# Kernel optimization log

Hardware: AMD Instinct MI355X
Metric: run time of the kernel (lower is better)

Reference implementation:

```python
import math
import jax
import jax.numpy as jnp
from jax import lax

D_MODEL = 1024
BATCH = 4
SEQ = 8192
DEPTH = 2

GRID_W = 64
CTX_LEN = 256

RW_HEADS = 6
RW_HEAD_DIM = 64
RW_WIDTH = 384
RW_DECAY_LORA = 64
RW_AAA_LORA = 64
RW_GATE_LORA = 128
RW_GN_EPS = 64e-5

S5_GROUPS = 16
S5_GROUP_CH = 16
S5_WIDTH = 256
S5_STATE = 64
S5_DT_MIN = 1e-3
S5_DT_MAX = 1e-1

ML_HEADS = 4
ML_HEAD_DIM = 96
ML_WIDTH = 384
ML_CHUNK = 64
ML_EPS = 1e-5

D_FF = 2816
N_BRANCH = 3
N_MOD = 9
LN_EPS = 1e-5
DEEPNORM_ALPHA = (2.0 * DEPTH) ** 0.25
DEEPNORM_BETA = (8.0 * DEPTH) ** -0.25

CONV_COLS = 3 * RW_WIDTH + 2 * ML_WIDTH
IN_SPLITS = (CONV_COLS, ML_WIDTH, ML_WIDTH, 4 * ML_HEADS, S5_WIDTH, RW_DECAY_LORA, RW_AAA_LORA, RW_GATE_LORA, N_BRANCH * D_MODEL)
IN_WIDTH = CONV_COLS + 2 * ML_WIDTH + 4 * ML_HEADS + S5_WIDTH + RW_DECAY_LORA + RW_AAA_LORA + RW_GATE_LORA + N_BRANCH * D_MODEL


def _split(z, sizes):
    parts, start = [], 0
    for s in sizes:
        parts.append(z[..., start:start + s])
        start += s
    return parts


def _standardize(x, eps):
    xf = x.astype(jnp.float32)
    xc = xf - jnp.mean(xf, axis=-1, keepdims=True)
    return xc * lax.rsqrt(jnp.mean(xc * xc, axis=-1, keepdims=True) + eps)


def _post_norm(x, delta, g, b):
    y = _standardize(DEEPNORM_ALPHA * x + delta, LN_EPS) * g.astype(jnp.float32) + b.astype(jnp.float32)
    return y.astype(x.dtype)


def _modulation(cvec, w, b):
    m = jnp.dot(jax.nn.silu(cvec), w) + b
    return jnp.split(m[..., None, :], N_MOD, axis=-1)


def _swiglu(u, wg, wu, wd):
    return jnp.dot(jax.nn.silu(jnp.dot(u, wg)) * jnp.dot(u, wu), wd)


def _ffn_half(x, shift, scale, gate, wg, wu, wd, g, b):
    u = x * (1.0 + scale) + shift
    return _post_norm(x, 0.5 * gate * _swiglu(u, wg, wu, wd), g, b)


def _conv_grid(z, w):
    b, l, ch = z.shape
    rows = l // GRID_W
    y = lax.conv_general_dilated(z.reshape(b, rows, GRID_W, ch), w[:, :, None, :].astype(z.dtype),
                                 window_strides=(1, 1), padding='SAME',
                                 dimension_numbers=('NHWC', 'HWIO', 'NHWC'), feature_group_count=ch)
    return y.reshape(b, l, ch)


def _conv_seq(z, w):
    wr = w[1].astype(z.dtype)
    zp = jnp.pad(z, ((0, 0), (1, 1), (0, 0)))
    return zp[:, :-2] * wr[0] + zp[:, 1:-1] * wr[1] + zp[:, 2:] * wr[2]


def _rwkv7_scan(r, w, k, v, kk, a, s0, reverse):
    def step(s, inp):
        r_t, w_t, k_t, v_t, kk_t, a_t = inp
        sa = jnp.einsum('bhvk,bhk->bhv', s, kk_t)
        s = s * w_t[:, :, None, :] - sa[..., None] * (kk_t * a_t)[:, :, None, :] + v_t[..., None] * k_t[:, :, None, :]
        return s, jnp.einsum('bhvk,bhk->bhv', s, r_t)
    xs = tuple(jnp.moveaxis(t, 1, 0) for t in (r, w, k, v, kk, a))
    s_fin, ys = lax.scan(step, s0, xs, reverse=reverse)
    return jnp.moveaxis(ys, 0, 1), s_fin


def _rwkv7_branch(r, k, v, w_dn, a_dn, g_dn, p, init):
    b, l, _ = r.shape
    f32 = jnp.float32
    hd = lambda t: t.astype(f32).reshape(b, l, RW_HEADS, RW_HEAD_DIM)
    rh, vh = hd(r), hd(v)
    kk = hd(k * p['rw_k_k'])
    kk = kk * lax.rsqrt(jnp.maximum(jnp.sum(kk * kk, axis=-1, keepdims=True), 1e-24))
    g = jnp.dot(jax.nn.sigmoid(g_dn), p['rw_g_up'])
    r_k = p['rw_r_k'].astype(f32)
    y_sum, bonus, finals = None, None, []
    for d, rev in enumerate((False, True)):
        w_log = -jax.nn.softplus(-(p['rw_w0'][d] + jnp.dot(jnp.tanh(w_dn), p['rw_w_up'][d]))) - 0.5
        decay = jnp.exp(-jnp.exp(w_log.astype(f32)))
        a = jax.nn.sigmoid(p['rw_a0'][d] + jnp.dot(a_dn, p['rw_a_up'][d]))
        k_d = hd(k * (1.0 + (a - 1.0) * p['rw_k_a']))
        s0 = jnp.zeros((b, RW_HEADS, RW_HEAD_DIM, RW_HEAD_DIM), f32) if init is None else init[d]
        y_d, s_d = _rwkv7_scan(rh, hd(decay), k_d, vh, kk, hd(a), s0, rev)
        bonus_d = jnp.sum(rh * k_d * r_k, axis=-1, keepdims=True) * vh
        y_sum = y_d if y_sum is None else y_sum + y_d
        bonus = bonus_d if bonus is None else bonus + bonus_d
        finals.append(s_d)
    y = _standardize(y_sum, RW_GN_EPS).reshape(b, l, RW_WIDTH) * p['rw_gn_g'].astype(f32) + p['rw_gn_b'].astype(f32)
    y = (y + bonus.reshape(b, l, RW_WIDTH)) * g
    return y.astype(r.dtype), finals


def _diag_combine(e1, e2):
    a1, b1 = e1
    a2, b2 = e2
    return a1 * a2, a2 * b1 + b2


def _s5_direction(ug, a_re, a_im, log_dt, b_re, b_im, c_re, c_im, x0, reverse):
    f32 = jnp.float32
    lam = lax.complex(jnp.minimum(a_re.astype(f32), -1e-4), a_im.astype(f32))
    a_bar = jnp.exp(lam * jnp.exp(log_dt.astype(f32))[:, None])
    b_bar = ((a_bar - 1.0) / lam)[..., None] * lax.complex(b_re.astype(f32), b_im.astype(f32))
    bu = jnp.einsum('blgh,gnh->blgn', ug.astype(jnp.complex64), b_bar)
    if reverse:
        bu = bu[:, ::-1]
    if x0 is not None:
        bu = bu.at[:, 0].add(a_bar * x0)
    a_seq = jnp.broadcast_to(a_bar, (1,) + bu.shape[1:])
    _, xs = lax.associative_scan(_diag_combine, (a_seq, bu), axis=1)
    y = jnp.einsum('blgn,ghn->blgh', xs, lax.complex(c_re.astype(f32), c_im.astype(f32))).real
    if reverse:
        y = y[:, ::-1]
    return y, xs[:, -1]


def _s5_branch(u, p, init):
    b, l, _ = u.shape
    f32 = jnp.float32
    ug = u.astype(f32).reshape(b, l, S5_GROUPS, S5_GROUP_CH)
    y = ug * p['s5_d'].astype(f32).reshape(S5_GROUPS, S5_GROUP_CH)
    finals = []
    for d, rev in enumerate((False, True)):
        y_d, x_d = _s5_direction(ug, p['s5_a_re'][d], p['s5_a_im'][d], p['s5_log_dt'][d],
                                 p['s5_b_re'][d], p['s5_b_im'][d], p['s5_c_re'][d], p['s5_c_im'][d],
                                 None if init is None else init[d], rev)
        y = y + y_d
        finals.append(x_d)
    y = jax.nn.gelu(y.reshape(b, l, S5_WIDTH))
    y = y * jax.nn.sigmoid(jnp.dot(y, p['s5_glu_w'].astype(f32)) + p['s5_glu_b'].astype(f32))
    return y.astype(u.dtype), finals


def _mlstm_direction(q, k, v, ig, fg, state0, reverse):
    if reverse:
        q, k, v, ig, fg = (t[:, ::-1] for t in (q, k, v, ig, fg))
    b, l, h, dh = q.shape
    nc = l // ML_CHUNK

    def chunks(t):
        t = t.reshape((b, nc, ML_CHUNK) + t.shape[2:])
        return jnp.moveaxis(jnp.moveaxis(t, 1, 0), 3, 2)

    lower_tri = jnp.tril(jnp.ones((ML_CHUNK, ML_CHUNK), dtype=bool))

    def step(carry, inp):
        c_prev, n_prev, m_prev = carry
        qc, kc, vc, ic, fc = inp
        bcum = jnp.cumsum(fc, axis=-1)
        logd = jnp.where(lower_tri, bcum[..., :, None] - bcum[..., None, :] + ic[..., None, :], -jnp.inf)
        log_inter = bcum + m_prev[..., None]
        m = jnp.maximum(log_inter, jnp.max(logd, axis=-1))
        inter = jnp.exp(log_inter - m)
        s = jnp.einsum('bhjd,bhsd->bhjs', qc, kc) * jnp.exp(logd - m[..., None])
        num = inter[..., None] * jnp.einsum('bhvk,bhjk->bhjv', c_prev, qc) + jnp.einsum('bhjs,bhsv->bhjv', s, vc)
        den = inter * jnp.einsum('bhk,bhjk->bhj', n_prev, qc) + jnp.sum(s, axis=-1)
        hc = num / jnp.maximum(jnp.abs(den), jnp.exp(-m))[..., None]
        b_last = bcum[..., -1]
        log_w = b_last[..., None] - bcum + ic
        m_new = jnp.maximum(b_last + m_prev, jnp.max(log_w, axis=-1))
        wgt = jnp.exp(log_w - m_new[..., None])
        dec = jnp.exp(b_last + m_prev - m_new)
        c_new = dec[..., None, None] * c_prev + jnp.einsum('bhs,bhsv,bhsk->bhvk', wgt, vc, kc)
        n_new = dec[..., None] * n_prev + jnp.einsum('bhs,bhsk->bhk', wgt, kc)
        return (c_new, n_new, m_new), hc

    state, hs = lax.scan(step, state0, tuple(chunks(t) for t in (q, k, v, ig, fg)))
    hs = jnp.moveaxis(jnp.moveaxis(hs, 2, 3), 0, 1).reshape(b, l, h, dh)
    if reverse:
        hs = hs[:, ::-1]
    return hs, state


def _mlstm_branch(q, k, v, o, gl, p, init):
    b, l, _ = q.shape
    f32 = jnp.float32
    hd = lambda t: t.astype(f32).reshape(b, l, ML_HEADS, ML_HEAD_DIM)
    qh = hd(jax.nn.silu(q))
    kh = hd(jax.nn.silu(k)) * (ML_HEAD_DIM ** -0.5)
    vh = hd(v)
    gates = gl.astype(f32).reshape(b, l, 2, 2, ML_HEADS) + p['ml_gate_b'].astype(f32)
    h_sum, finals = None, []
    for d, rev in enumerate((False, True)):
        if init is None:
            s0 = (jnp.zeros((b, ML_HEADS, ML_HEAD_DIM, ML_HEAD_DIM), f32),
                  jnp.zeros((b, ML_HEADS, ML_HEAD_DIM), f32),
                  jnp.zeros((b, ML_HEADS), f32))
        else:
            s0 = init[d]
        h_d, s_d = _mlstm_direction(qh, kh, vh, gates[:, :, d, 0], jax.nn.log_sigmoid(gates[:, :, d, 1]), s0, rev)
# ... rest of the reference not shown
```

## Files before the change

kernel.hip:

```cpp
#include <hip/hip_runtime.h>
#include <hip/hip_cooperative_groups.h>
#include <cstdio>
namespace cg = cooperative_groups;

typedef unsigned short bf16_t;
typedef _Float16 hf;
typedef hf hf4 __attribute__((ext_vector_type(4)));
typedef hf hf8 __attribute__((ext_vector_type(8)));
typedef __attribute__((ext_vector_type(8))) short bf16x8;
typedef __attribute__((ext_vector_type(4))) float f32x4;
typedef unsigned int u32x4 __attribute__((ext_vector_type(4)));

#define M_LAT 32768
#define M_ALL 33792
#define NTHR 256
#define LDS_BYTES 73728
#define ALPHA 1.41421356237f

#define W_GU0 0
#define W_D0 5767168
#define W_GU1 8650752
#define W_D1 14417920
#define W_IN 17301504
#define W_WUP0 23740416
// ... 303 lines not shown
  }
}
__device__ __forceinline__ void ph_z_s5(const P& p, char* lds) {
  EPI_VARS
  float* Z = S5_Z(p);
  const int Mt = 264; const int ntile = Mt * 2;
  for (int it = 0;; ++it) {
    int tm, tn; if (!tile_map(it, Mt, 2, 2, tm, tn)) break; const int m0 = tm * 128;
    f32x4 acc[4][4]; ZERO_ACC(acc)
    gemm_main(p.U + (size_t)m0 * 1024, 1024, p.W + W_IN + (size_t)(2704 + tn * 128) * 1024, 1024, 1024, acc, lds);
    EPI_BEGIN(m0, tn * 128)
      Z[(size_t)row * 256 + col] = val;
    EPI_END
  }
}
__device__ __forceinline__ void ph_z_ml(const P& p, char* lds) {
  EPI_VARS
  hf* Z = ML_Z(p); float* GL = ML_GL(p);
  const int Mt = 264; const int ntile = Mt * 13;
  for (int it = 0;; ++it) {
    int tm, tn; if (!tile_map(it, Mt, 13, 13, tm, tn)) break; const int m0 = tm * 128;
    f32x4 acc[4][4]; ZERO_ACC(acc)
    gemm_main(p.U + (size_t)m0 * 1024, 1024, p.W + W_IN + (size_t)(1152 + tn * 128) * 1024, 1024, 1024, acc, lds);
    if (tn < 12) {
      EPI_BEGIN(m0, tn * 128)
        Z[(size_t)row * 1536 + col] = (hf)val;
      EPI_END
    } else {
      EPI_BEGIN(m0, 0)
        if (col < 16) GL[(size_t)row * 16 + col] = val;
      EPI_END
    }
  }
}

__device__ __forceinline__ void ph_conv(const P& p, int l, int which) {
  const int nch = which == 0 ? 144 : 96;
  const int ldin = which == 0 ? 1152 : 1536;
  const hf* Zin = which == 0 ? RW_ZRW(p) : ML_Z(p);
  const int cbase = which == 0 ? 0 : 1152;
  const float* cw = p.in[12] + (size_t)l * 9 * 1920;
  const size_t total = (size_t)M_ALL * nch;
  for (size_t idx = (size_t)blockIdx.x * NTHR + get_tid(); idx < (total + 63) / 64 * 64; idx += (size_t)gridDim.x * NTHR) {
    const bool act = idx < total;
    const int m = act ? (int)(idx / nch) : 0; const int ch = act ? (int)(idx % nch) : 0; const int c0 = ch * 8;
    float o[8];
#pragma unroll
    for (int i = 0; i < 8; ++i) o[i] = 0.f;
    if (m < M_LAT) {
      const int bb = m >> 13, tt = m & 8191, gr = tt >> 6, gc = tt & 63;
#pragma unroll
      for (int dr = -1; dr <= 1; ++dr)
#pragma unroll
        for (int dc = -1; dc <= 1; ++dc) {
          const int rr = gr + dr, cc = gc + dc;
          if (rr >= 0 && rr < 128 && cc >= 0 && cc < 64) {
            const int mm = (bb << 13) + rr * 64 + cc;
            hf8 z = *(const hf8*)(Zin + (size_t)mm * ldin + c0);
            const float* w = cw + ((dr + 1) * 3 + (dc + 1)) * 1920 + cbase + c0;
            float4 w0 = *(const float4*)w, w1 = *(const float4*)(w + 4);
            o[0] += (float)z[0] * w0.x; o[1] += (float)z[1] * w0.y; o[2] += (float)z[2] * w0.z; o[3] += (float)z[3] * w0.w;
            o[4] += (float)z[4] * w1.x; o[5] += (float)z[5] * w1.y; o[6] += (float)z[6] * w1.z; o[7] += (float)z[7] * w1.w;
          }
        }
    } else {
      const int tt = (m - M_LAT) & 255;
#pragma unroll
      for (int dc = -1; dc <= 1; ++dc) {
        const int t2 = tt + dc;
        if (t2 >= 0 && t2 < 256) {
          hf8 z = *(const hf8*)(Zin + (size_t)(m + dc) * ldin + c0);
          const float* w = cw + (3 + (dc + 1)) * 1920 + cbase + c0;
          float4 w0 = *(const float4*)w, w1 = *(const float4*)(w + 4);
          o[0] += (float)z[0] * w0.x; o[1] += (float)z[1] * w0.y; o[2] += (float)z[2] * w0.z; o[3] += (float)z[3] * w0.w;
          o[4] += (float)z[4] * w1.x; o[5] += (float)z[5] * w1.y; o[6] += (float)z[6] * w1.z; o[7] += (float)z[7] * w1.w;
        }
      }
    }
    if (which == 0) {
      const bool isk = act && (c0 >= 384) && (c0 < 768);
      float kkv[8]; float ss = 0.f;
      if (isk) {
        const float* kkw = p.in[18] + (size_t)l * 384 + (c0 - 384);
#pragma unroll
        for (int i = 0; i < 8; ++i) { kkv[i] = o[i] * kkw[i]; ss += kkv[i] * kkv[i]; }
      } else {
#pragma unroll
        for (int i = 0; i < 8; ++i) kkv[i] = 0.f;
      }
      ss += __shfl_xor(ss, 1); ss += __shfl_xor(ss, 2); ss += __shfl_xor(ss, 4);
      if (act) {
        hf8 ov;
#pragma unroll
        for (int i = 0; i < 8; ++i) ov[i] = (hf)o[i];
        *(hf8*)(RW_RKV(p) + (size_t)m * 1152 + c0) = ov;
        if (isk) {
          const float rn = rsqrtf(fmaxf(ss, 1e-24f));
          hf8 kv;
#pragma unroll
          for (int i = 0; i < 8; ++i) kv[i] = (hf)(kkv[i] * rn);
          *(hf8*)(RW_KK(p) + (size_t)m * 384 + (c0 - 384)) = kv;
        }
      }
    } else if (act) {
      const float sc = c0 >= 384 ? 0.10206207261596575f : 1.f;
      hf8 ov;
#pragma unroll
      for (int i = 0; i < 8; ++i) ov[i] = (hf)(siluf_(o[i]) * sc);
      *(hf8*)(ML_QK(p) + (size_t)m * 768 + c0) = ov;
    }
  }
}

__device__ __forceinline__ void ph_lora(const P& p, int l, char* lds) {
  EPI_VARS
  hf* ZRW = RW_ZRW(p); const hf* RKV = RW_RKV(p); const bf16_t* LA = RW_LA(p); const hf* KK = RW_KK(p);
  hf* KD = RW_KD(p); hf* KA = RW_KA(p);
  const int Mt = 264; const int ntile = Mt * 15;
  for (int it = 0;; ++it) {
    int tm, q; if (!tile_map(it, Mt, 15, 15, tm, q)) break; const int job = q / 3, tn = q % 3; const int m0 = tm * 128, n0 = tn * 128;
    f32x4 acc[4][4]; ZERO_ACC(acc)
    if (job < 2) {
      const int d = job;
      gemm_main(LA + (size_t)m0 * 256, 256, p.W + (d ? W_WUP1 : W_WUP0) + (size_t)n0 * 64, 64, 64, acc, lds);
      const float* w0 = p.in[13] + (size_t)(l * 2 + d) * 384;
      EPI_BEGIN(m0, n0)
        const float e = sigmoidf_(w0[col] + val) * 0.6065306597126334f;
        ZRW[(size_t)row * 1152 + d * 384 + col] = (hf)(-expm1f(-e));
      EPI_END
    } else if (job < 4) {
      const int d = job - 2;
      gemm_main(LA + (size_t)m0 * 256 + 64, 256, p.W + (d ? W_AUP1 : W_AUP0) + (size_t)n0 * 64, 64, 64, acc, lds);
      const float* a0 = p.in[15] + (size_t)(l * 2 + d) * 384; const float* kaw = p.in[19] + (size_t)l * 384;
      EPI_ROW_BEGIN(m0)
        const int cb = n0 + wc * 64 + fr;
        const hf* kp = RKV + (size_t)row * 1152 + 384 + cb; const hf* kkp = KK + (size_t)row * 384 + cb;
        hf* kdp = KD + ((size_t)d * M_ALL + row) * 384 + cb; hf* kap = KA + ((size_t)d * M_ALL + row) * 384 + cb;
#pragma unroll
        for (int n = 0; n < 4; ++n) {
          const float a = sigmoidf_(a0[cb + n * 16] + acc[m][n][j]);
          kdp[n * 16] = (hf)((float)kp[n * 16] * (1.f + (a - 1.f) * kaw[cb + n * 16]));
          kap[n * 16] = (hf)((float)kkp[n * 16] * a);
        }
      EPI_ROW_END
    } else {
      gemm_main(LA + (size_t)m0 * 256 + 128, 256, p.W + W_GUP + (size_t)n0 * 128, 128, 128, acc, lds);
      EPI_BEGIN(m0, n0)
        ZRW[(size_t)row * 1152 + 768 + col] = (hf)val;
      EPI_END
    }
  }
}

#define RW_CH 32
#define RW_BUF 21504
__device__ __forceinline__ void ph_rwscan(const P& p, char* lds) {
  const hf* ZRW = RW_ZRW(p); hf* RKV = RW_RKV(p); const hf* KK = RW_KK(p);
  const int tid = get_tid(), lane = tid & 63, wid = tid >> 6;
  char* ybuf = lds + 3 * RW_BUF;
  for (int t = blockIdx.x; t < 192; t += gridDim.x) {
    const int rqq = t & 3, h = (t >> 2) % 6, b = (t / 24) & 3, d = t / 96;
    const int rsub = lane >> 4, g = lane & 15; const int rl = wid * 4 + rsub;
    const int sgn = d ? -1 : 1;
    const int sstep = tid >> 3, sseg = tid & 7;
    const hf* g_r = RKV + h * 64 + sseg * 8; const hf* g_kk = KK + h * 64 + sseg * 8; const hf* g_dd = ZRW + d * 384 + h * 64 + sseg * 8;
    const hf* g_kd = RW_KD(p) + (size_t)d * M_ALL * 384 + h * 64 + sseg * 8; const hf* g_ka = RW_KA(p) + (size_t)d * M_ALL * 384 + h * 64 + sseg * 8;
    const hf* g_v = RKV + 768 + h * 64 + rqq * 16 + (tid & 1) * 8;
    hf* g_y = d == 0 ? (RKV + 384 + h * 64 + rqq * 16 + (tid & 1) * 8) : (RW_YR(p) + h * 64 + rqq * 16 + (tid & 1) * 8);
    const int ldy = d == 0 ? 1152 : 384;
    uint4 q0, q1, q2, q3, q4, q5;
#define RW_M0(pp) ((pp) < 256 ? (M_LAT + b * 256 + (d ? 255 - (pp) : (pp))) : (b * 8192 + (d ? 8447 - (pp) : (pp) - 256)))
#define RW_GLOAD(c) { const int mb_ = RW_M0((c) * RW_CH); const size_t mm = (size_t)(mb_ + sgn * sstep); \
      q0 = *(const uint4*)(g_r + mm * 1152); q1 = *(const uint4*)(g_kk + mm * 384); q2 = *(const uint4*)(g_dd + mm * 1152); \
      q3 = *(const uint4*)(g_kd + mm * 384); q4 = *(const uint4*)(g_ka + mm * 384); \
      if (tid < 64) { const size_t mv = (size_t)(mb_ + sgn * (tid >> 1)); q5 = *(const uint4*)(g_v + mv * 1152); } }
#define RW_SSTORE(c) { char* bb_ = lds + ((c) % 3) * RW_BUF + sstep * 128 + sseg * 16; \
      *(uint4*)(bb_) = q0; *(uint4*)(bb_ + 4096) = q1; *(uint4*)(bb_ + 8192) = q2; *(uint4*)(bb_ + 12288) = q3; *(uint4*)(bb_ + 16384) = q4; \
      if (tid < 64) *(uint4*)(lds + ((c) % 3) * RW_BUF + 20480 + tid * 16) = q5; }
    float S0 = 0.f, S1 = 0.f, S2 = 0.f, S3 = 0.f;
    RW_GLOAD(0) RW_SSTORE(0)
    RW_GLOAD(1) RW_SSTORE(1)
    __syncthreads();
    const int NCH = 8448 / RW_CH;
    for (int c = 0; c < NCH; ++c) {
      if (c + 2 < NCH) RW_GLOAD(c + 2)
      if (c > 0 && tid < 64) {
        const int mb_ = RW_M0((c - 1) * RW_CH); const size_t mv = (size_t)(mb_ + sgn * (tid >> 1));
        *(uint4*)(g_y + mv * ldy) = *(const uint4*)(ybuf + ((c - 1) & 1) * 1024 + tid * 16);
      }
      const char* cb = lds + (c % 3) * RW_BUF + g * 8;
      hf* yb = (hf*)(ybuf + (c & 1) * 1024) + rl;
      const char* vb = lds + (c % 3) * RW_BUF + 20480 + rl * 2;
      hf4 r4 = *(const hf4*)(cb), k4 = *(const hf4*)(cb + 4096), d4 = *(const hf4*)(cb + 8192), kd4 = *(const hf4*)(cb + 12288), ka4 = *(const hf4*)(cb + 16384);
      hf vh = *(const hf*)(vb);
#pragma unroll
      for (int s = 0; s < RW_CH; ++s) {
        hf4 r4n = r4, k4n = k4, d4n = d4, kd4n = kd4, ka4n = ka4; hf vhn = vh;
        if (s + 1 < RW_CH) {
          r4n = *(const hf4*)(cb + (s + 1) * 128); k4n = *(const hf4*)(cb + 4096 + (s + 1) * 128); d4n = *(const hf4*)(cb + 8192 + (s + 1) * 128);
          kd4n = *(const hf4*)(cb + 12288 + (s + 1) * 128); ka4n = *(const hf4*)(cb + 16384 + (s + 1) * 128); vhn = *(const hf*)(vb + (s + 1) * 32);
        }
        const float vv = (float)vh;
        float sa = S0 * (float)k4[0] + S1 * (float)k4[1] + S2 * (float)k4[2] + S3 * (float)k4[3];
        sa = rowsum16(sa);
        S0 = fmaf(-S0, (float)d4[0], S0); S1 = fmaf(-S1, (float)d4[1], S1); S2 = fmaf(-S2, (float)d4[2], S2); S3 = fmaf(-S3, (float)d4[3], S3);
        S0 = fmaf(vv, (float)kd4[0], S0); S1 = fmaf(vv, (float)kd4[1], S1); S2 = fmaf(vv, (float)kd4[2], S2); S3 = fmaf(vv, (float)kd4[3], S3);
        S0 = fmaf(-sa, (float)ka4[0], S0); S1 = fmaf(-sa, (float)ka4[1], S1); S2 = fmaf(-sa, (float)ka4[2], S2); S3 = fmaf(-sa, (float)ka4[3], S3);
        float y = S0 * (float)r4[0] + S1 * (float)r4[1] + S2 * (float)r4[2] + S3 * (float)r4[3];
        y = rowsum16(y);
        if (g == 0) yb[s * 16] = (hf)y;
        r4 = r4n; k4 = k4n; d4 = d4n; kd4 = kd4n; ka4 = ka4n; vh = vhn;
      }
      if (c + 2 < NCH) RW_SSTORE(c + 2)
      __syncthreads();
    }
    if (tid < 64) {
      const int mb_ = RW_M0((NCH - 1) * RW_CH); const size_t mv = (size_t)(mb_ + sgn * (tid >> 1));
      *(uint4*)(g_y + mv * ldy) = *(const uint4*)(ybuf + ((NCH - 1) & 1) * 1024 + tid * 16);
    }
    __syncthreads();
  }
}

__device__ __forceinline__ void ph_rwpost(const P& p, int l) {
  const hf* ZRW = RW_ZRW(p); const hf* RKV = RW_RKV(p); const hf* YR = RW_YR(p);
  const int lane = get_tid() & 63, wid = get_tid() >> 6;
  const int nw = gridDim.x * 4;
  for (int t = blockIdx.x * 4 + wid; t < M_ALL * 6; t += nw) {
    const int m = t / 6, h = t % 6; const int c = h * 64 + lane;
    const float ys = (float)RKV[(size_t)m * 1152 + 384 + c] + (float)YR[(size_t)m * 384 + c];
    const float mean = wavesum(ys) * (1.f / 64.f);
    const float xc = ys - mean;
    const float var = wavesum(xc * xc) * (1.f / 64.f);
    float y = xc * rsqrtf(var + 64e-5f) * p.in[21][(size_t)l * 384 + c] + p.in[22][(size_t)l * 384 + c];
    const float r = (float)RKV[(size_t)m * 1152 + c], v = (float)RKV[(size_t)m * 1152 + 768 + c];
    const float rk = p.in[20][(size_t)l * 384 + c];
    const float kd0 = (float)RW_KD(p)[(size_t)m * 384 + c], kd1 = (float)RW_KD(p)[((size_t)M_ALL + m) * 384 + c];
    const float bs = wavesum(r * (kd0 + kd1) * rk);
    y = (y + bs * v) * (float)ZRW[(size_t)m * 1152 + 768 + c];
    p.Y[(size_t)m * 1024 + c] = f2bf(y);
  }
}

struct S5C { float ar, ai; float br[16], bi[16]; };
__device__ __forceinline__ void s5_consts(const P& p, int l, int d, int g, int n, S5C& c) {
  const int ig = (l * 2 + d) * 16 + g;
  const float lr = fminf(p.in[23][(size_t)ig * 64 + n], -1e-4f), li = p.in[24][(size_t)ig * 64 + n];
  const float dt = expf(p.in[25][ig]);
  const float mag = expf(lr * dt);
  c.ar = mag * cosf(li * dt); c.ai = mag * sinf(li * dt);
  const float nr = c.ar - 1.f, ni = c.ai; const float den = 1.f / (lr * lr + li * li);
  const float cr = (nr * lr + ni * li) * den, ci = (ni * lr - nr * li) * den;
  const float* bre = p.in[26] + ((size_t)ig * 64 + n) * 16; const float* bim = p.in[27] + ((size_t)ig * 64 + n) * 16;
#pragma unroll
  for (int h = 0; h < 16; ++h) { const float xr = bre[h], xi = bim[h]; c.br[h] = cr * xr - ci * xi; c.bi[h] = cr * xi + ci * xr; }
}
__device__ __forceinline__ int s5_m0(int b, int tc) { return tc < 128 ? b * 8192 + tc * 64 : M_LAT + b * 256 + (tc - 128) * 64; }
__device__ __forceinline__ int chain_pos(int d, int tc) { return d == 0 ? (tc < 128 ? tc + 4 : tc - 128) : (tc < 128 ? 131 - tc : 131 - tc); }
__device__ __forceinline__ void ph_s5_pass(const P& p, int l, int pass, char* lds) {
  const int lane = get_tid() & 63, wid = get_tid() >> 6;
  float* ub = (float*)lds + wid * 2048;
  float* yb = ub + 1024;
  const float* Z = S5_Z(p); float2* E = S5_E(p); const float2* X = S5_X(p); bf16_t* YG = S5_YG(p);
  const int nw = gridDim.x * 4;
  for (int t = blockIdx.x * 4 + wid; t < 4 * 132 * 16; t += nw) {
    const int g = t & 15, tc = (t >> 4) % 132, b = t / (16 * 132);
    const int m0 = s5_m0(b, tc);
#pragma unroll
    for (int i = 0; i < 4; ++i) { const int e = lane + i * 64; const int tok = e >> 2, q = e & 3;
      *(float4*)(ub + tok * 16 + q * 4) = *(const float4*)(Z + (size_t)(m0 + tok) * 256 + g * 16 + q * 4); }
    __builtin_amdgcn_s_waitcnt(0);
    __builtin_amdgcn_wave_barrier();
    for (int d = 0; d < 2; ++d) {
      S5C c; s5_consts(p, l, d, g, lane, c);
      const int cp = chain_pos(d, tc);
      const size_t sidx = (((size_t)(d * 4 + b) * 132 + cp) * 16 + g) * 64 + lane;
      float xr = 0.f, xi = 0.f;
      float cre[16], cim[16];
      if (pass == 3) {
        float2 x0 = X[sidx]; xr = x0.x; xi = x0.y;
        const int ig = (l * 2 + d) * 16 + g;
#pragma unroll
        for (int h = 0; h < 16; ++h) { cre[h] = p.in[28][((size_t)ig * 16 + h) * 64 + lane]; cim[h] = p.in[29][((size_t)ig * 16 + h) * 64 + lane]; }
      }
      for (int j = 0; j < 64; ++j) {
        const int tok = d ? 63 - j : j;
        float br = 0.f, bi = 0.f;
        const float* u = ub + tok * 16;
#pragma unroll
        for (int h = 0; h < 16; ++h) { const float uv = u[h]; br += c.br[h] * uv; bi += c.bi[h] * uv; }
        const float nr = c.ar * xr - c.ai * xi + br, ni = c.ar * xi + c.ai * xr + bi;
        xr = nr; xi = ni;
        if (pass == 3) {
          float pp[16];
#pragma unroll
          for (int h = 0; h < 16; ++h) pp[h] = cre[h] * xr - cim[h] * xi;
#pragma unroll
          for (int i = 0; i < 8; ++i) { const bool hi = lane & 1; float snd = hi ? pp[i] : pp[i + 8]; float rcv = __shfl_xor(snd, 1); pp[i] = (hi ? pp[i + 8] : pp[i]) + rcv; }
#pragma unroll
          for (int i = 0; i < 4; ++i) { const bool hi = lane & 2; float snd = hi ? pp[i] : pp[i + 4]; float rcv = __shfl_xor(snd, 2); pp[i] = (hi ? pp[i + 4] : pp[i]) + rcv; }
#pragma unroll
          for (int i = 0; i < 2; ++i) { const bool hi = lane & 4; float snd = hi ? pp[i] : pp[i + 2]; float rcv = __shfl_xor(snd, 4); pp[i] = (hi ? pp[i + 2] : pp[i]) + rcv; }
          { const bool hi = lane & 8; float snd = hi ? pp[0] : pp[1]; float rcv = __shfl_xor(snd, 8); pp[0] = (hi ? pp[1] : pp[0]) + rcv; }
          float tot = pp[0]; tot += __shfl_xor(tot, 16); tot += __shfl_xor(tot, 32);
          if (lane < 16) {
            const int hh = ((lane & 1) ? 8 : 0) + ((lane & 2) ? 4 : 0) + ((lane & 4) ? 2 : 0) + ((lane & 8) ? 1 : 0);
            if (d == 0) yb[tok * 16 + hh] = tot; else yb[tok * 16 + hh] += tot;
          }
        }
      }
      if (pass == 1) E[sidx] = make_float2(xr, xi);
    }
    if (pass == 3) {
      __builtin_amdgcn_s_waitcnt(0);
      __builtin_amdgcn_wave_barrier();
#pragma unroll
      for (int i = 0; i < 16; ++i) {
        const int e = lane + i * 64; const int tok = e >> 4, h = e & 15;
        float y = yb[e] + p.in[30][(size_t)l * 256 + g * 16 + h] * ub[e];
        const float inner = 0.7978845608028654f * (y + 0.044715f * y * y * y);
        y = 0.5f * y * (1.f + tanhf(inner));
        YG[(size_t)(m0 + tok) * 256 + g * 16 + h] = f2bf(y);
      }
    }
    __builtin_amdgcn_s_waitcnt(0);
    __builtin_amdgcn_wave_barrier();
  }
}
__device__ __forceinline__ void ph_s5_carry(const P& p, int l) {
  const float2* E = S5_E(p); float2* X = S5_X(p);
  for (int t = blockIdx.x * NTHR + get_tid(); t < 8192; t += gridDim.x * NTHR) {
    const int n = t & 63, g = (t >> 6) & 15, b = (t >> 10) & 3, d = t >> 12;
    const int ig = (l * 2 + d) * 16 + g;
    const float lr = fminf(p.in[23][(size_t)ig * 64 + n], -1e-4f), li = p.in[24][(size_t)ig * 64 + n];
    const float dt = expf(p.in[25][ig]);
    const float mag = expf(lr * dt * 64.f);
    float ar = expf(lr * dt) * cosf(li * dt), ai = expf(lr * dt) * sinf(li * dt);
#pragma unroll
    for (int i = 0; i < 6; ++i) { const float r2 = ar * ar - ai * ai, i2 = 2.f * ar * ai; ar = r2; ai = i2; }
    (void)mag;
    float xr = 0.f, xi = 0.f;
    const size_t base = (((size_t)(d * 4 + b) * 132) * 16 + g) * 64 + n;
    for (int cp0 = 0; cp0 < 132; cp0 += 12) {
      float2 ev[12];
#pragma unroll
      for (int u = 0; u < 12; ++u) ev[u] = E[base + (size_t)(cp0 + u) * 1024];
#pragma unroll
      for (int u = 0; u < 12; ++u) {
        X[base + (size_t)(cp0 + u) * 1024] = make_float2(xr, xi);
        const float nr = ar * xr - ai * xi + ev[u].x, ni = ar * xi + ai * xr + ev[u].y;
        xr = nr; xi = ni;
      }
    }
  }
}
__device__ __forceinline__ void ph_glu(const P& p, int l, char* lds) {
  EPI_VARS
  const bf16_t* YG = S5_YG(p);
  const int Mt = 264; const int ntile = Mt * 2;
  const float* gb = p.in[32] + (size_t)l * 256;
  for (int it = 0;; ++it) {
    int tm, tn; if (!tile_map(it, Mt, 2, 2, tm, tn)) break; const int m0 = tm * 128, n0 = tn * 128;
    f32x4 acc[4][4]; ZERO_ACC(acc)
    gemm_main(YG + (size_t)m0 * 256, 256, p.W + W_GLU + (size_t)n0 * 256, 256, 256, acc, lds);
    EPI_BEGIN(m0, n0)
      const float y = bf2f(YG[(size_t)row * 256 + col]);
      p.Y[(size_t)row * 1024 + 384 + col] = f2bf(y * sigmoidf_(val + gb[col]));
    EPI_END
  }
}

__device__ __forceinline__ float logsigf_(float x) { return fminf(x, 0.f) - log1pf(__expf(-fabsf(x))); }
__device__ __forceinline__ void ml_gates(const P& p, int l, int d, int h, int m0, int lane, float& bcum, float& ic) {
  const int tok = d ? 63 - lane : lane;
  const float* gl = ML_GL(p) + (size_t)(m0 + tok) * 16;
  const float* gb = p.in[33] + (size_t)(l * 2 + d) * 8;
  ic = gl[d * 8 + h] + gb[h];
  float f = logsigf_(gl[d * 8 + 4 + h] + gb[4 + h]);
#pragma unroll
  for (int o = 1; o < 64; o <<= 1) { float v = __shfl_up(f, o); if (lane >= o) f += v; }
  bcum = f;
}
__device__ __forceinline__ void ml_gates2(const P& p, int l, int d, int h, int m0, int lane, float& bc, float& ic, float& tot) {
  const float* gl = ML_GL(p) + (size_t)(m0 + lane) * 16;
  const float* gb = p.in[33] + (size_t)(l * 2 + d) * 8;
  ic = gl[d * 8 + h] + gb[h];
  const float f0 = logsigf_(gl[d * 8 + 4 + h] + gb[4 + h]);
  float f = f0;
#pragma unroll
  for (int o = 1; o < 64; o <<= 1) { float v = __shfl_up(f, o); if (lane >= o) f += v; }
  tot = __shfl(f, 63);
  bc = d ? (tot - f + f0) : f;
}
#define MLQ 208
#define MLS 144
__device__ __forceinline__ void ph_ml_a(const P& p, int l, char* lds) {
  char* vt = lds; char* kt = lds + 13824; float* wg = (float*)(lds + 27648);
  const int tid = get_tid(), lane = tid & 63, wid = tid >> 6, fr = lane & 15, fq = lane >> 4;
  const hf* QK = ML_QK(p); const hf* Z = ML_Z(p);
  for (int t = blockIdx.x; t < 4224; t += gridDim.x) {
    const int tc = t % 132, h = (t / 132) & 3, b = (t / 528) & 3, d = t / 2112;
    const int m0 = s5_m0(b, tc); const int cp = chain_pos(d, tc);
    const size_t task = ((size_t)((d * 4 + b) * 4 + h)) * 132 + cp;
    if (wid == 0) {
      float bc, ic, tot; ml_gates2(p, l, d, h, m0, lane, bc, ic, tot);
      const float lw = tot - bc + ic;
      float mx = lw;
      for (int o = 32; o > 0; o >>= 1) mx = fmaxf(mx, __shfl_xor(mx, o));
      wg[lane] = __expf(lw - mx);
      if (lane == 0) { ML_SC(p)[task * 2] = mx; ML_SC(p)[task * 2 + 1] = tot; }
    }
    __syncthreads();
    for (int e = tid; e < 64 * 12; e += NTHR) {
      const int tok = e & 63, q = e >> 6;
      const hf8 kv = *(const hf8*)(QK + (size_t)(m0 + tok) * 768 + 384 + h * 96 + q * 8);
      const hf8 vv = *(const hf8*)(Z + (size_t)(m0 + tok) * 1536 + 768 + h * 96 + q * 8);
      const float w = wg[tok];
#pragma unroll
      for (int i = 0; i < 8; ++i) {
        *(hf*)(kt + (q * 8 + i) * MLS + tok * 2) = kv[i];
        *(hf*)(vt + (q * 8 + i) * MLS + tok * 2) = (hf)((float)vv[i] * w);
      }
    }
    __syncthreads();
    float* dc = ML_DC(p) + task * 9216;
#pragma unroll 1
    for (int bi = 0; bi < 9; ++bi) {
      const int idx = wid * 9 + bi; const int mb = idx / 6, nb = idx % 6;
      f32x4 acc = (f32x4){0.f, 0.f, 0.f, 0.f};
#pragma unroll
      for (int ks = 0; ks < 2; ++ks) {
        const hf8 af = *(const hf8*)(vt + (mb * 16 + fr) * MLS + ks * 64 + fq * 16);
        const hf8 bf = *(const hf8*)(kt + (nb * 16 + fr) * MLS + ks * 64 + fq * 16);
        acc = __builtin_amdgcn_mfma_f32_16x16x32_f16(af, bf, acc, 0, 0, 0);
      }
#pragma unroll
      for (int j = 0; j < 4; ++j) dc[(mb * 16 + fq * 4 + j) * 96 + nb * 16 + fr] = acc[j];
    }
    if (tid < 96) {
      float s = 0.f;
      for (int j = 0; j < 64; ++j) s += wg[j] * (float)*(const hf*)(kt + tid * MLS + j * 2);
      ML_DN(p)[task * 96 + tid] = s;
    }
    __syncthreads();
  }
}
__device__ __forceinline__ void ph_ml_b(const P& p) {
  float* DC = ML_DC(p); float* DN = ML_DN(p); const float* SC = ML_SC(p); float* MP = ML_MP(p);
  for (int t = blockIdx.x * NTHR + get_tid(); t < 32 * 9312; t += gridDim.x * NTHR) {
    const int chain = t / 9312, e = t % 9312;
    float cur = 0.f, mprev = 0.f;
    for (int cp0 = 0; cp0 < 132; cp0 += 12) {
      float dl[12], ml_[12], bl_[12];
#pragma unroll
      for (int u = 0; u < 12; ++u) {
        const size_t task = (size_t)chain * 132 + cp0 + u;
        dl[u] = e < 9216 ? DC[task * 9216 + e] : DN[task * 96 + (e - 9216)];
        ml_[u] = SC[task * 2]; bl_[u] = SC[task * 2 + 1];
      }
#pragma unroll
      for (int u = 0; u < 12; ++u) {
        const size_t task = (size_t)chain * 132 + cp0 + u;
        float* slot = e < 9216 ? DC + task * 9216 + e : DN + task * 96 + (e - 9216);
        *slot = cur;
        if (e == 0) MP[task] = mprev;
        const float mnew = fmaxf(bl_[u] + mprev, ml_[u]);
        cur = __expf(bl_[u] + mprev - mnew) * cur + __expf(ml_[u] - mnew) * dl[u];
        mprev = mnew;
      }
    }
  }
}
__device__ __forceinline__ void ph_ml_c(const P& p, int l, char* lds) {
  char* qs = lds; char* ks = lds + 13312; char* vt = lds + 26624; char* cs = lds + 40448; char* ps = lds + 60416;
  float* fl = (float*)(lds + 69632);
  float* bc = fl; float* icv = fl + 128; float* mr = fl + 256; float* inter = fl + 320; float* den = fl + 384; float* nq = fl + 448; float* nst = fl + 512;
  const int tid = get_tid(), lane = tid & 63, wid = tid >> 6, fr = lane & 15, fq = lane >> 4;
  const hf* QK = ML_QK(p); const hf* Z = ML_Z(p);
  for (int t = blockIdx.x; t < 2112; t += gridDim.x) {
// ... 345 lines not shown
```

Before: 12.29 ms.

## Restructure RWKV scan staging and move S5 output projection onto MFMA

The RWKV scan now stages chunks of 16 steps, converted to fp32 in LDS, with the load work split between two thread groups. The state update uses packed two-wide FMAs, and the second row reduction is deferred through a per-wave partial buffer in LDS instead of shuffles. The S5 pass-3 output projection (C·x) now stores fp16 states per 16-token block in LDS and computes the product with 16x16x32 f16 MFMA, replacing the shuffle-based reduction. The aim is to cut shuffle and conversion overhead on both serial scans, at the cost of fp16 precision for the S5 C projection and extra LDS traffic. Several wave barriers and waitcnts in the S5 pass are removed, which may be a synchronization risk.

```diff
diff --git a/kernel.hip b/kernel.hip
--- a/kernel.hip
+++ b/kernel.hip
@@ -479,71 +479,93 @@
   }
 }
 
-#define RW_CH 32
+typedef float f32x2 __attribute__((ext_vector_type(2)));
+#define RW_CH 16
 #define RW_BUF 21504
+__device__ __forceinline__ void rw_cvt_store(char* dst, uint4 q) {
+  const hf8 h = __builtin_bit_cast(hf8, q);
+  f32x4 a, b;
+  a[0] = (float)h[0]; a[1] = (float)h[1]; a[2] = (float)h[2]; a[3] = (float)h[3];
+  b[0] = (float)h[4]; b[1] = (float)h[5]; b[2] = (float)h[6]; b[3] = (float)h[7];
+  *(f32x4*)dst = a; *(f32x4*)(dst + 16) = b;
+}
 __device__ __forceinline__ void ph_rwscan(const P& p, char* lds) {
   const hf* ZRW = RW_ZRW(p); hf* RKV = RW_RKV(p); const hf* KK = RW_KK(p);
   const int tid = get_tid(), lane = tid & 63, wid = tid >> 6;
-  char* ybuf = lds + 3 * RW_BUF;
+  char* pbuf = lds + 3 * RW_BUF + wid * 2048;
+  char* ybuf = lds + 3 * RW_BUF + 8192;
   for (int t = blockIdx.x; t < 192; t += gridDim.x) {
     const int rqq = t & 3, h = (t >> 2) % 6, b = (t / 24) & 3, d = t / 96;
     const int rsub = lane >> 4, g = lane & 15; const int rl = wid * 4 + rsub;
     const int sgn = d ? -1 : 1;
-    const int sstep = tid >> 3, sseg = tid & 7;
-    const hf* g_r = RKV + h * 64 + sseg * 8; const hf* g_kk = KK + h * 64 + sseg * 8; const hf* g_dd = ZRW + d * 384 + h * 64 + sseg * 8;
-    const hf* g_kd = RW_KD(p) + (size_t)d * M_ALL * 384 + h * 64 + sseg * 8; const hf* g_ka = RW_KA(p) + (size_t)d * M_ALL * 384 + h * 64 + sseg * 8;
-    const hf* g_v = RKV + 768 + h * 64 + rqq * 16 + (tid & 1) * 8;
+    const bool grpA = tid < 128; const int t2 = tid & 127;
+    const int sstep = t2 >> 3, sseg = t2 & 7;
+    const hf* g0 = grpA ? (RKV + h * 64 + sseg * 8) : (RW_KD(p) + (size_t)d * M_ALL * 384 + h * 64 + sseg * 8);
+    const size_t ld0 = grpA ? 1152 : 384;
+    const hf* g1 = grpA ? (KK + h * 64 + sseg * 8) : (RW_KA(p) + (size_t)d * M_ALL * 384 + h * 64 + sseg * 8);
+    const hf* g2 = grpA ? (ZRW + d * 384 + h * 64 + sseg * 8) : (RKV + 768 + h * 64 + rqq * 16 + (t2 & 1) * 8);
+    const int s2 = grpA ? sstep : (t2 >> 1);
+    const bool has2 = grpA || t2 < 32;
+    const int o0 = (grpA ? 0 : 12288) + sstep * 256 + sseg * 32;
+    const int o1 = (grpA ? 4096 : 16384) + sstep * 256 + sseg * 32;
+    const int o2 = grpA ? (8192 + sstep * 256 + sseg * 32) : (20480 + (t2 >> 1) * 64 + (t2 & 1) * 32);
     hf* g_y = d == 0 ? (RKV + 384 + h * 64 + rqq * 16 + (tid & 1) * 8) : (RW_YR(p) + h * 64 + rqq * 16 + (tid & 1) * 8);
     const int ldy = d == 0 ? 1152 : 384;
-    uint4 q0, q1, q2, q3, q4, q5;
+    uint4 q0, q1, q2;
 #define RW_M0(pp) ((pp) < 256 ? (M_LAT + b * 256 + (d ? 255 - (pp) : (pp))) : (b * 8192 + (d ? 8447 - (pp) : (pp) - 256)))
 #define RW_GLOAD(c) { const int mb_ = RW_M0((c) * RW_CH); const size_t mm = (size_t)(mb_ + sgn * sstep); \
-      q0 = *(const uint4*)(g_r + mm * 1152); q1 = *(const uint4*)(g_kk + mm * 384); q2 = *(const uint4*)(g_dd + mm * 1152); \
-      q3 = *(const uint4*)(g_kd + mm * 384); q4 = *(const uint4*)(g_ka + mm * 384); \
-      if (tid < 64) { const size_t mv = (size_t)(mb_ + sgn * (tid >> 1)); q5 = *(const uint4*)(g_v + mv * 1152); } }
-#define RW_SSTORE(c) { char* bb_ = lds + ((c) % 3) * RW_BUF + sstep * 128 + sseg * 16; \
-      *(uint4*)(bb_) = q0; *(uint4*)(bb_ + 4096) = q1; *(uint4*)(bb_ + 8192) = q2; *(uint4*)(bb_ + 12288) = q3; *(uint4*)(bb_ + 16384) = q4; \
-      if (tid < 64) *(uint4*)(lds + ((c) % 3) * RW_BUF + 20480 + tid * 16) = q5; }
-    float S0 = 0.f, S1 = 0.f, S2 = 0.f, S3 = 0.f;
+      q0 = *(const uint4*)(g0 + mm * ld0); q1 = *(const uint4*)(g1 + mm * 384); \
+      if (has2) { const size_t m2 = (size_t)(mb_ + sgn * s2); q2 = *(const uint4*)(g2 + m2 * 1152); } }
+#define RW_SSTORE(c) { char* bb_ = lds + ((c) % 3) * RW_BUF; rw_cvt_store(bb_ + o0, q0); rw_cvt_store(bb_ + o1, q1); if (has2) rw_cvt_store(bb_ + o2, q2); }
+    f32x2 S01 = (f32x2){0.f, 0.f}, S23 = (f32x2){0.f, 0.f};
     RW_GLOAD(0) RW_SSTORE(0)
     RW_GLOAD(1) RW_SSTORE(1)
     __syncthreads();
     const int NCH = 8448 / RW_CH;
     for (int c = 0; c < NCH; ++c) {
       if (c + 2 < NCH) RW_GLOAD(c + 2)
-      if (c > 0 && tid < 64) {
+      if (c > 0 && tid < 32) {
         const int mb_ = RW_M0((c - 1) * RW_CH); const size_t mv = (size_t)(mb_ + sgn * (tid >> 1));
-        *(uint4*)(g_y + mv * ldy) = *(const uint4*)(ybuf + ((c - 1) & 1) * 1024 + tid * 16);
-      }
-      const char* cb = lds + (c % 3) * RW_BUF + g * 8;
-      hf* yb = (hf*)(ybuf + (c & 1) * 1024) + rl;
-      const char* vb = lds + (c % 3) * RW_BUF + 20480 + rl * 2;
-      hf4 r4 = *(const hf4*)(cb), k4 = *(const hf4*)(cb + 4096), d4 = *(const hf4*)(cb + 8192), kd4 = *(const hf4*)(cb + 12288), ka4 = *(const hf4*)(cb + 16384);
-      hf vh = *(const hf*)(vb);
+        *(uint4*)(g_y + mv * ldy) = *(const uint4*)(ybuf + ((c - 1) & 1) * 512 + tid * 16);
+      }
+      const char* cb = lds + (c % 3) * RW_BUF + g * 16;
+      const char* vb = lds + (c % 3) * RW_BUF + 20480 + rl * 4;
+      f32x4 R4[RW_CH], K4[RW_CH], D4[RW_CH], KD4[RW_CH], KA4[RW_CH]; float VV[RW_CH];
+#define RW_LDS(s_) { R4[s_] = *(const f32x4*)(cb + (s_) * 256); K4[s_] = *(const f32x4*)(cb + 4096 + (s_) * 256); D4[s_] = *(const f32x4*)(cb + 8192 + (s_) * 256); \
+        KD4[s_] = *(const f32x4*)(cb + 12288 + (s_) * 256); KA4[s_] = *(const f32x4*)(cb + 16384 + (s_) * 256); VV[s_] = *(const float*)(vb + (s_) * 64); }
+      RW_LDS(0) RW_LDS(1) RW_LDS(2)
 #pragma unroll
       for (int s = 0; s < RW_CH; ++s) {
-        hf4 r4n = r4, k4n = k4, d4n = d4, kd4n = kd4, ka4n = ka4; hf vhn = vh;
-        if (s + 1 < RW_CH) {
-          r4n = *(const hf4*)(cb + (s + 1) * 128); k4n = *(const hf4*)(cb + 4096 + (s + 1) * 128); d4n = *(const hf4*)(cb + 8192 + (s + 1) * 128);
-          kd4n = *(const hf4*)(cb + 12288 + (s + 1) * 128); ka4n = *(const hf4*)(cb + 16384 + (s + 1) * 128); vhn = *(const hf*)(vb + (s + 1) * 32);
-        }
-        const float vv = (float)vh;
-        float sa = S0 * (float)k4[0] + S1 * (float)k4[1] + S2 * (float)k4[2] + S3 * (float)k4[3];
+        if (s + 3 < RW_CH) RW_LDS(s + 3)
+        const f32x4 r4 = R4[s], k4 = K4[s], d4 = D4[s], kd4 = KD4[s], ka4 = KA4[s]; const float vv = VV[s];
+        const f32x2 k01 = {k4[0], k4[1]}, k23 = {k4[2], k4[3]}, d01 = {d4[0], d4[1]}, d23 = {d4[2], d4[3]};
+        const f32x2 kd01 = {kd4[0], kd4[1]}, kd23 = {kd4[2], kd4[3]}, ka01 = {ka4[0], ka4[1]}, ka23 = {ka4[2], ka4[3]};
+        const f32x2 r01 = {r4[0], r4[1]}, r23 = {r4[2], r4[3]};
+        const f32x2 sa2 = __builtin_elementwise_fma(S23, k23, S01 * k01);
+        float sa = sa2[0] + sa2[1];
         sa = rowsum16(sa);
-        S0 = fmaf(-S0, (float)d4[0], S0); S1 = fmaf(-S1, (float)d4[1], S1); S2 = fmaf(-S2, (float)d4[2], S2); S3 = fmaf(-S3, (float)d4[3], S3);
-        S0 = fmaf(vv, (float)kd4[0], S0); S1 = fmaf(vv, (float)kd4[1], S1); S2 = fmaf(vv, (float)kd4[2], S2); S3 = fmaf(vv, (float)kd4[3], S3);
-        S0 = fmaf(-sa, (float)ka4[0], S0); S1 = fmaf(-sa, (float)ka4[1], S1); S2 = fmaf(-sa, (float)ka4[2], S2); S3 = fmaf(-sa, (float)ka4[3], S3);
-        float y = S0 * (float)r4[0] + S1 * (float)r4[1] + S2 * (float)r4[2] + S3 * (float)r4[3];
-        y = rowsum16(y);
-        if (g == 0) yb[s * 16] = (hf)y;
-        r4 = r4n; k4 = k4n; d4 = d4n; kd4 = kd4n; ka4 = ka4n; vh = vhn;
+        const f32x2 vv2 = {vv, vv}; const f32x2 nsa = {-sa, -sa};
+        f32x2 T01 = __builtin_elementwise_fma(-S01, d01, S01), T23 = __builtin_elementwise_fma(-S23, d23, S23);
+        T01 = __builtin_elementwise_fma(vv2, kd01, T01); T23 = __builtin_elementwise_fma(vv2, kd23, T23);
+        S01 = __builtin_elementwise_fma(nsa, ka01, T01); S23 = __builtin_elementwise_fma(nsa, ka23, T23);
+        const f32x2 y2 = __builtin_elementwise_fma(S23, r23, S01 * r01);
+        *(float*)(pbuf + (((s & 7) * 4 + rsub) * 16 + g) * 4) = y2[0] + y2[1];
+        if ((s & 7) == 7) {
+          if (lane < 32) {
+            const char* pr = pbuf + lane * 64;
+            const f32x4 a0 = *(const f32x4*)(pr), a1 = *(const f32x4*)(pr + 16), a2 = *(const f32x4*)(pr + 32), a3 = *(const f32x4*)(pr + 48);
+            const f32x4 sm = (a0 + a1) + (a2 + a3);
+            const float y = (sm[0] + sm[1]) + (sm[2] + sm[3]);
+            *(hf*)(ybuf + (c & 1) * 512 + (((s >> 3) * 8 + (lane >> 2)) * 16 + wid * 4 + (lane & 3)) * 2) = (hf)y;
+          }
+        }
       }
       if (c + 2 < NCH) RW_SSTORE(c + 2)
       __syncthreads();
     }
-    if (tid < 64) {
+    if (tid < 32) {
       const int mb_ = RW_M0((NCH - 1) * RW_CH); const size_t mv = (size_t)(mb_ + sgn * (tid >> 1));
-      *(uint4*)(g_y + mv * ldy) = *(const uint4*)(ybuf + ((NCH - 1) & 1) * 1024 + tid * 16);
+      *(uint4*)(g_y + mv * ldy) = *(const uint4*)(ybuf + ((NCH - 1) & 1) * 512 + tid * 16);
     }
     __syncthreads();
   }
@@ -585,9 +607,9 @@
 __device__ __forceinline__ int s5_m0(int b, int tc) { return tc < 128 ? b * 8192 + tc * 64 : M_LAT + b * 256 + (tc - 128) * 64; }
 __device__ __forceinline__ int chain_pos(int d, int tc) { return d == 0 ? (tc < 128 ? tc + 4 : tc - 128) : (tc < 128 ? 131 - tc : 131 - tc); }
 __device__ __forceinline__ void ph_s5_pass(const P& p, int l, int pass, char* lds) {
-  const int lane = get_tid() & 63, wid = get_tid() >> 6;
-  float* ub = (float*)lds + wid * 2048;
-  float* yb = ub + 1024;
+  const int tid = get_tid(), lane = tid & 63, wid = tid >> 6, fr = lane & 15, fq = lane >> 4;
+  float* ub = (float*)(lds + wid * 8448);
+  char* xs = lds + wid * 8448 + 4096;
   const float* Z = S5_Z(p); float2* E = S5_E(p); const float2* X = S5_X(p); bf16_t* YG = S5_YG(p);
   const int nw = gridDim.x * 4;
   for (int t = blockIdx.x * 4 + wid; t < 4 * 132 * 16; t += nw) {
@@ -596,62 +618,68 @@
 #pragma unroll
     for (int i = 0; i < 4; ++i) { const int e = lane + i * 64; const int tok = e >> 2, q = e & 3;
       *(float4*)(ub + tok * 16 + q * 4) = *(const float4*)(Z + (size_t)(m0 + tok) * 256 + g * 16 + q * 4); }
-    __builtin_amdgcn_s_waitcnt(0);
-    __builtin_amdgcn_wave_barrier();
+    f32x4 yacc[4];
+#pragma unroll
+    for (int i = 0; i < 4; ++i) yacc[i] = (f32x4){0.f, 0.f, 0.f, 0.f};
     for (int d = 0; d < 2; ++d) {
       S5C c; s5_consts(p, l, d, g, lane, c);
       const int cp = chain_pos(d, tc);
       const size_t sidx = (((size_t)(d * 4 + b) * 132 + cp) * 16 + g) * 64 + lane;
       float xr = 0.f, xi = 0.f;
-      float cre[16], cim[16];
+      hf8 cf[4];
       if (pass == 3) {
         float2 x0 = X[sidx]; xr = x0.x; xi = x0.y;
         const int ig = (l * 2 + d) * 16 + g;
 #pragma unroll
-        for (int h = 0; h < 16; ++h) { cre[h] = p.in[28][((size_t)ig * 16 + h) * 64 + lane]; cim[h] = p.in[29][((size_t)ig * 16 + h) * 64 + lane]; }
-      }
-      for (int j = 0; j < 64; ++j) {
-        const int tok = d ? 63 - j : j;
-        float br = 0.f, bi = 0.f;
-        const float* u = ub + tok * 16;
-#pragma unroll
-        for (int h = 0; h < 16; ++h) { const float uv = u[h]; br += c.br[h] * uv; bi += c.bi[h] * uv; }
-        const float nr = c.ar * xr - c.ai * xi + br, ni = c.ar * xi + c.ai * xr + bi;
-        xr = nr; xi = ni;
+        for (int ks = 0; ks < 4; ++ks) {
+          const int c0 = ks * 32 + fq * 8;
+          const float* src_ = (c0 < 64 ? p.in[28] : p.in[29]) + ((size_t)ig * 16 + fr) * 64 + (c0 & 63);
+          const float sg = c0 < 64 ? 1.f : -1.f;
+          const float4 v0 = *(const float4*)src_, v1 = *(const float4*)(src_ + 4);
+          cf[ks][0] = (hf)(sg * v0.x); cf[ks][1] = (hf)(sg * v0.y); cf[ks][2] = (hf)(sg * v0.z); cf[ks][3] = (hf)(sg * v0.w);
+          cf[ks][4] = (hf)(sg * v1.x); cf[ks][5] = (hf)(sg * v1.y); cf[ks][6] = (hf)(sg * v1.z); cf[ks][7] = (hf)(sg * v1.w);
+        }
+      }
+#pragma unroll 1
+      for (int jb = 0; jb < 4; ++jb) {
+        const int tb = d ? 3 - jb : jb;
+#pragma unroll 4
+        for (int jj = 0; jj < 16; ++jj) {
+          const int t16 = d ? 15 - jj : jj;
+          const float* u = ub + (tb * 16 + t16) * 16;
+          float br = 0.f, bi = 0.f;
+#pragma unroll
+          for (int h = 0; h < 16; ++h) { const float uv = u[h]; br += c.br[h] * uv; bi += c.bi[h] * uv; }
+          const float nr = c.ar * xr - c.ai * xi + br, ni = c.ar * xi + c.ai * xr + bi;
+          xr = nr; xi = ni;
+          if (pass == 3) { *(hf*)(xs + t16 * 272 + lane * 2) = (hf)xr; *(hf*)(xs + t16 * 272 + 128 + lane * 2) = (hf)xi; }
+        }
         if (pass == 3) {
-          float pp[16];
-#pragma unroll
-          for (int h = 0; h < 16; ++h) pp[h] = cre[h] * xr - cim[h] * xi;
-#pragma unroll
-          for (int i = 0; i < 8; ++i) { const bool hi = lane & 1; float snd = hi ? pp[i] : pp[i + 8]; float rcv = __shfl_xor(snd, 1); pp[i] = (hi ? pp[i + 8] : pp[i]) + rcv; }
-#pragma unroll
-          for (int i = 0; i < 4; ++i) { const bool hi = lane & 2; float snd = hi ? pp[i] : pp[i + 4]; float rcv = __shfl_xor(snd, 2); pp[i] = (hi ? pp[i + 4] : pp[i]) + rcv; }
-#pragma unroll
-          for (int i = 0; i < 2; ++i) { const bool hi = lane & 4; float snd = hi ? pp[i] : pp[i + 2]; float rcv = __shfl_xor(snd, 4); pp[i] = (hi ? pp[i + 2] : pp[i]) + rcv; }
-          { const bool hi = lane & 8; float snd = hi ? pp[0] : pp[1]; float rcv = __shfl_xor(snd, 8); pp[0] = (hi ? pp[1] : pp[0]) + rcv; }
-          float tot = pp[0]; tot += __shfl_xor(tot, 16); tot += __shfl_xor(tot, 32);
-          if (lane < 16) {
-            const int hh = ((lane & 1) ? 8 : 0) + ((lane & 2) ? 4 : 0) + ((lane & 4) ? 2 : 0) + ((lane & 8) ? 1 : 0);
-            if (d == 0) yb[tok * 16 + hh] = tot; else yb[tok * 16 + hh] += tot;
+          f32x4 acc = (f32x4){0.f, 0.f, 0.f, 0.f};
+#pragma unroll
+          for (int ks = 0; ks < 4; ++ks) {
+            const hf8 af = *(const hf8*)(xs + fr * 272 + ks * 64 + fq * 16);
+            acc = __builtin_amdgcn_mfma_f32_16x16x32_f16(af, cf[ks], acc, 0, 0, 0);
           }
+#pragma unroll
+          for (int i = 0; i < 4; ++i) if (i == tb) yacc[i] += acc;
         }
       }
       if (pass == 1) E[sidx] = make_float2(xr, xi);
     }
     if (pass == 3) {
-      __builtin_amdgcn_s_waitcnt(0);
-      __builtin_amdgcn_wave_barrier();
-#pragma unroll
-      for (int i = 0; i < 16; ++i) {
-        const int e = lane + i * 64; const int tok = e >> 4, h = e & 15;
-        float y = yb[e] + p.in[30][(size_t)l * 256 + g * 16 + h] * ub[e];
-        const float inner = 0.7978845608028654f * (y + 0.044715f * y * y * y);
-        y = 0.5f * y * (1.f + tanhf(inner));
-        YG[(size_t)(m0 + tok) * 256 + g * 16 + h] = f2bf(y);
-      }
-    }
-    __builtin_amdgcn_s_waitcnt(0);
-    __builtin_amdgcn_wave_barrier();
+      const float dsk = p.in[30][(size_t)l * 256 + g * 16 + fr];
+#pragma unroll
+      for (int i = 0; i < 4; ++i)
+#pragma unroll
+        for (int j = 0; j < 4; ++j) {
+          const int tok = i * 16 + fq * 4 + j;
+          float y = yacc[i][j] + dsk * ub[tok * 16 + fr];
+          const float inner = 0.7978845608028654f * (y + 0.044715f * y * y * y);
+          y = 0.5f * y * (1.f + tanhf(inner));
+          YG[(size_t)(m0 + tok) * 256 + g * 16 + fr] = f2bf(y);
+        }
+    }
   }
 }
 __device__ __forceinline__ void ph_s5_carry(const P& p, int l) {
```

Result: faster. 11.40 ms (-7.2%).
